# Performance work log

Hardware: AMD Instinct MI355X
Metric: run time of the kernel (lower is better)

The kernel has to match this reference:

```python
import jax, jax.numpy as jnp
from jax import lax

D_MODEL = 1024
BATCH = 4
SEQ = 8192
DEPTH = 1

N_META = 16
HEAD_DIM = 64
SB_HEADS = D_MODEL // (2 * HEAD_DIM)
RW_HEADS = D_MODEL // (2 * HEAD_DIM)
SB_WIDTH = SB_HEADS * HEAD_DIM
RW_WIDTH = RW_HEADS * HEAD_DIM
DECAY_LORA = 64
AAA_LORA = 64
GATE_LORA = 128
RW_SHIFT_WIDTH = 3 * RW_WIDTH + DECAY_LORA + AAA_LORA + GATE_LORA
P_IN = 3 * SB_WIDTH + RW_SHIFT_WIDTH + 2 * D_MODEL
D_FF = -(-8 * D_MODEL // (3 * 256)) * 256
Q_BLOCK = 128
RMS_EPS = 1e-6
GN_EPS = 64e-5


def rms_norm(x, g):
    xf = x.astype(jnp.float32)
    y = xf * lax.rsqrt(jnp.mean(xf * xf, axis=-1, keepdims=True) + RMS_EPS)
    return (y * g.astype(jnp.float32)).astype(x.dtype)


def token_shift(p, mu):
    prev = jnp.pad(p, ((0, 0), (1, 0), (0, 0)))[:, :-1]
    return p + mu * (prev - p)


def sb_block(q_blk, q_pos, k, v):
    T = k.shape[2]
    z = jnp.einsum('bhqd,bhsd->bhqs', q_blk, k).astype(jnp.float32) * (HEAD_DIM ** -0.5)
    visible = jnp.arange(T)[None, :] < q_pos[:, None]
    neg_log_1m_beta = jnp.where(visible, jax.nn.softplus(z), 0.0)
    between = lax.cumsum(neg_log_1m_beta, axis=3, reverse=True) - neg_log_1m_beta
    weights = jnp.where(visible, jnp.exp(jax.nn.log_sigmoid(z) - between), 0.0)
    return jnp.einsum('bhqs,bhsd->bhqd', weights.astype(v.dtype), v)


def stick_breaking_attention(q, k, v):
    B, T, _ = q.shape
    S = T - N_META
    nb = S // Q_BLOCK
    to_heads = lambda t: t.reshape(B, T, SB_HEADS, HEAD_DIM).transpose(0, 2, 1, 3)
    q, k, v = to_heads(q), to_heads(k), to_heads(v)
    lead = sb_block(q[:, :, :N_META], jnp.arange(N_META), k, v)
    qb = q[:, :, N_META:].reshape(B, SB_HEADS, nb, Q_BLOCK, HEAD_DIM).transpose(2, 0, 1, 3, 4)
    starts = N_META + Q_BLOCK * jnp.arange(nb)
    body = lambda args: sb_block(args[0], args[1] + jnp.arange(Q_BLOCK), k, v)
    out = lax.map(body, (qb, starts))
    out = out.transpose(1, 2, 0, 3, 4).reshape(B, SB_HEADS, S, HEAD_DIM)
    o = jnp.concatenate([lead, out], axis=2)
    return o.transpose(0, 2, 1, 3).reshape(B, T, SB_WIDTH)


def rwkv7_scan(r, decay, k, v, kk, a):
    B, T, H, N = r.shape

    def step(S, inp):
        r_t, w_t, k_t, v_t, kk_t, a_t = inp
        sa = jnp.einsum('bhvk,bhk->bhv', S, -kk_t)
        S = (S * w_t[:, :, None, :] + sa[..., None] * (kk_t * a_t)[:, :, None, :]
             + v_t[..., None] * k_t[:, :, None, :])
        y = jnp.einsum('bhvk,bhk->bhv', S, r_t)
        return S, y

    xs = tuple(jnp.moveaxis(t, 1, 0) for t in (r, decay, k, v, kk, a))
    S0 = jnp.zeros((B, H, N, N), jnp.float32)
    _, ys = lax.scan(step, S0, xs)
    return jnp.moveaxis(ys, 0, 1)


def rwkv7_time_mix(r, k, v, xw, xa, xg, decay_up, decay_base, aaa_up, aaa_base, gate_up,
                   k_k, k_a, r_k, ln_gain, ln_bias):
    B, T, _ = r.shape
    f32 = jnp.float32
    heads = lambda t: t.astype(f32).reshape(B, T, RW_HEADS, HEAD_DIM)
    w_log = -jax.nn.softplus(-(decay_base + jnp.tanh(xw) @ decay_up)) - 0.5
    decay = jnp.exp(-jnp.exp(w_log.astype(f32)))
    a = jax.nn.sigmoid(aaa_base + xa @ aaa_up)
    g = jax.nn.sigmoid(xg) @ gate_up
    kk = heads(k * k_k)
    kk = kk / jnp.maximum(jnp.sqrt(jnp.sum(kk * kk, axis=-1, keepdims=True)), 1e-12)
    k = k * (1.0 + (a - 1.0) * k_a)
    rh, kh, vh, ah = heads(r), heads(k), heads(v), heads(a)
    y = rwkv7_scan(rh, heads(decay), kh, vh, kk, ah)
    mu = jnp.mean(y, axis=-1, keepdims=True)
    var = jnp.mean(jnp.square(y - mu), axis=-1, keepdims=True)
    y = ((y - mu) * lax.rsqrt(var + GN_EPS)).reshape(B, T, RW_WIDTH)
    y = y * ln_gain.astype(f32) + ln_bias.astype(f32)
    bonus = jnp.sum(rh * kh * r_k.astype(f32), axis=-1, keepdims=True) * vh
    y = (y + bonus.reshape(B, T, RW_WIDTH)) * g.astype(f32)
    return y.astype(r.dtype)


def setup_inputs(seed: int = 0) -> dict:
    key = jax.random.key(seed)
    ks = jax.random.split(key, 26)
    nrm = lambda k, shape, s: jax.random.normal(k, shape, jnp.float32) * s
    L = DEPTH
    return {
        'x': nrm(ks[0], (BATCH, SEQ, D_MODEL), 1.0),
        'meta_tokens': nrm(ks[1], (N_META, D_MODEL), 1.0),
        'norm_mix_pre': 1.0 + nrm(ks[2], (L, D_MODEL), 0.05),
        'norm_mix_post': 1.0 + nrm(ks[3], (L, D_MODEL), 0.05),
        'w_in': nrm(ks[4], (L, D_MODEL, P_IN), D_MODEL ** -0.5),
        'rw_shift_mu': jax.random.uniform(ks[5], (L, RW_SHIFT_WIDTH), jnp.float32),
        'rw_decay_up': nrm(ks[6], (L, DECAY_LORA, RW_WIDTH), 0.5 * DECAY_LORA ** -0.5),
        'rw_decay_base': jax.random.uniform(ks[7], (L, RW_WIDTH), jnp.float32, -6.0, -1.0),
        'rw_aaa_up': nrm(ks[8], (L, AAA_LORA, RW_WIDTH), AAA_LORA ** -0.5),
        'rw_aaa_base': nrm(ks[9], (L, RW_WIDTH), 0.1),
        'rw_gate_up': nrm(ks[10], (L, GATE_LORA, RW_WIDTH), GATE_LORA ** -0.5),
        'rw_k_k': 0.85 + nrm(ks[11], (L, RW_WIDTH), 0.1),
        'rw_k_a': 1.0 + nrm(ks[12], (L, RW_WIDTH), 0.1),
        'rw_r_k': nrm(ks[13], (L, RW_HEADS, HEAD_DIM), 0.1),
        'rw_ln_gain': 1.0 + nrm(ks[14], (L, RW_WIDTH), 0.05),
        'rw_ln_bias': nrm(ks[15], (L, RW_WIDTH), 0.02),
        'w_branch_sb': nrm(ks[16], (L, SB_WIDTH, D_MODEL), SB_WIDTH ** -0.5),
        'w_branch_rw': nrm(ks[17], (L, RW_WIDTH, D_MODEL), RW_WIDTH ** -0.5),
        'w_out': nrm(ks[18], (L, D_MODEL, D_MODEL), D_MODEL ** -0.5),
        'norm_ffn_pre': 1.0 + nrm(ks[19], (L, D_MODEL), 0.05),
        'norm_ffn_post': 1.0 + nrm(ks[20], (L, D_MODEL), 0.05),
        'w_ffn_gate': nrm(ks[21], (L, D_MODEL, D_FF), D_MODEL ** -0.5),
        'w_ffn_up': nrm(ks[22], (L, D_MODEL, D_FF), D_MODEL ** -0.5),
        'w_ffn_down': nrm(ks[23], (L, D_FF, D_MODEL), D_FF ** -0.5),
    }


def reference(x, meta_tokens, norm_mix_pre, norm_mix_post, w_in, rw_shift_mu, rw_decay_up,
              rw_decay_base, rw_aaa_up, rw_aaa_base, rw_gate_up, rw_k_k, rw_k_a, rw_r_k,
              rw_ln_gain, rw_ln_bias, w_branch_sb, w_branch_rw, w_out, norm_ffn_pre,
              norm_ffn_post, w_ffn_gate, w_ffn_up, w_ffn_down):
    B = x.shape[0]
    meta = jnp.broadcast_to(meta_tokens[None].astype(x.dtype), (B, N_META, D_MODEL))
    h = jnp.concatenate([meta, x], axis=1)
    cut = [3 * SB_WIDTH, 3 * SB_WIDTH + RW_SHIFT_WIDTH, 3 * SB_WIDTH + RW_SHIFT_WIDTH + D_MODEL]
    rw_cut = [RW_WIDTH, 2 * RW_WIDTH, 3 * RW_WIDTH, 3 * RW_WIDTH + DECAY_LORA,
              3 * RW_WIDTH + DECAY_LORA + AAA_LORA]
    for l in range(DEPTH):
        u = rms_norm(h, norm_mix_pre[l]) @ w_in[l]
        u_sb, u_rw, gate_sb, gate_rw = jnp.split(u, cut, axis=-1)
        sq, sk, sv = jnp.split(u_sb, 3, axis=-1)
        o_sb = stick_breaking_attention(sq, sk, sv)
        u_rw = token_shift(u_rw, rw_shift_mu[l])
        rr, rk, rv, rxw, rxa, rxg = jnp.split(u_rw, rw_cut, axis=-1)
        o_rw = rwkv7_time_mix(rr, rk, rv, rxw, rxa, rxg, rw_decay_up[l], rw_decay_base[l],
                              rw_aaa_up[l], rw_aaa_base[l], rw_gate_up[l], rw_k_k[l], rw_k_a[l],
                              rw_r_k[l], rw_ln_gain[l], rw_ln_bias[l])
        merged = (jax.nn.sigmoid(gate_sb) * (o_sb @ w_branch_sb[l])
                  + jax.nn.sigmoid(gate_rw) * (o_rw @ w_branch_rw[l]))
        h = h + rms_norm(merged @ w_out[l], norm_mix_post[l])
        f = rms_norm(h, norm_ffn_pre[l])
        f = (jax.nn.silu(f @ w_ffn_gate[l]) * (f @ w_ffn_up[l])) @ w_ffn_down[l]
        h = h + rms_norm(f, norm_ffn_post[l])
    return h[:, N_META:]
```

## Files before the change

### kernel.hip

```cpp
#include <hip/hip_runtime.h>
#include <hip/hip_cooperative_groups.h>
#include <cstdio>
#include <cstdint>
#include <type_traits>
namespace cg = cooperative_groups;

#ifndef MULTI_LAUNCH
#define MULTI_LAUNCH 0
#endif

typedef unsigned short bf16_t;
typedef short bf16x8 __attribute__((ext_vector_type(8)));
typedef float f32x4 __attribute__((ext_vector_type(4)));
typedef float f32x2 __attribute__((ext_vector_type(2)));
typedef unsigned u32x2 __attribute__((ext_vector_type(2)));
typedef unsigned u32x4 __attribute__((ext_vector_type(4)));
typedef _Float16 h16x2 __attribute__((ext_vector_type(2)));
typedef _Float16 h16x4 __attribute__((ext_vector_type(4)));
typedef _Float16 h16x8 __attribute__((ext_vector_type(8)));

constexpr int D = 1024, NB = 4, SEQ = 8192, NMETA = 16, T = SEQ + NMETA, TP = 8320, MP = NB * TP, MS = NB * SEQ;
constexpr int PIN = 5376, DFF = 2816, NH = 8, RWS = 1792;
constexpr float RMS_EPS = 1e-6f, GN_EPS = 64e-5f;

// ... 343 lines not shown
    const int ntn = N / 128, kb = tile / ntn, nb = tile % ntn, k0 = kb * 64, n0 = nb * 128, tid = threadIdx.x;
    f32x4 v[4];
#pragma unroll
    for (int i = 0; i < 4; ++i) { const int idx = tid + 512 * i, kk = idx >> 5, n4 = idx & 31; v[i] = *(const f32x4*)(src + (size_t)(k0 + kk) * N + n0 + n4 * 4); }
#pragma unroll
    for (int i = 0; i < 4; ++i) { const int idx = tid + 512 * i, kk = idx >> 5, n4 = idx & 31;
#pragma unroll
        for (int c = 0; c < 4; ++c) scr[kk * 129 + n4 * 4 + c] = v[i][c]; }
    __syncthreads();
#pragma unroll
    for (int i = 0; i < 2; ++i) {
        const int o = tid + 512 * i, n = o >> 3, kc = (o & 7) * 8;
        u32x4 w;
        w.x = pk_bf16(scr[(kc + 0) * 129 + n], scr[(kc + 1) * 129 + n]); w.y = pk_bf16(scr[(kc + 2) * 129 + n], scr[(kc + 3) * 129 + n]);
        w.z = pk_bf16(scr[(kc + 4) * 129 + n], scr[(kc + 5) * 129 + n]); w.w = pk_bf16(scr[(kc + 6) * 129 + n], scr[(kc + 7) * 129 + n]);
        const int f = n0 + n;
        const int drow = mode == 0 ? f : ((f >> 7) * 256 + (mode == 2 ? 128 : 0) + (f & 127));
        *(u32x4*)(dst + (size_t)drow * ldd + koff + k0 + kc) = w;
    }
    __syncthreads();
}

__device__ __forceinline__ void phase0(const Params& p) {
    unsigned char* ws = p.ws;
    if (blockIdx.x == 0 && threadIdx.x < 64) ((unsigned*)(ws + WS_CTL))[threadIdx.x] = 0u;
    constexpr int J0 = 16 * 42, J1 = 8 * 8, J3 = 16 * 8, J4 = 16 * 22, J6 = 44 * 8, J7 = 4, J9 = 8;
    constexpr int NT = J0 + 2 * J1 + J3 + 2 * J4 + J6 + 2 * J7 + J9;
    constexpr int NR = MP / 32;
    for (int it = blockIdx.x; it < NT + NR; it += gridDim.x) {
        if (it >= NR) {
            int r = it - NR;
            if (r < J0) { transpose_tile(p.in[4], D, PIN, (bf16_t*)(ws + WS_WIN), D, 0, 0, r); continue; } r -= J0;
            if (r < J1) { transpose_tile(p.in[16], 512, D, (bf16_t*)(ws + WS_WSB), 512, 0, 0, r); continue; } r -= J1;
            if (r < J1) { transpose_tile(p.in[17], 512, D, (bf16_t*)(ws + WS_WRW), 512, 0, 0, r); continue; } r -= J1;
            if (r < J3) { transpose_tile(p.in[18], D, D, (bf16_t*)(ws + WS_WOUT), D, 0, 0, r); continue; } r -= J3;
            if (r < J4) { transpose_tile(p.in[21], D, DFF, (bf16_t*)(ws + WS_WGU), D, 0, 1, r); continue; } r -= J4;
            if (r < J4) { transpose_tile(p.in[22], D, DFF, (bf16_t*)(ws + WS_WGU), D, 0, 2, r); continue; } r -= J4;
            if (r < J6) { transpose_tile(p.in[23], DFF, D, (bf16_t*)(ws + WS_WD), DFF, 0, 0, r); continue; } r -= J6;
            if (r < J7) { transpose_tile(p.in[6], 64, 512, (bf16_t*)(ws + WS_WL), 256, 0, 0, r); continue; } r -= J7;
            if (r < J7) { transpose_tile(p.in[8], 64, 512, (bf16_t*)(ws + WS_WL), 256, 64, 0, r); continue; } r -= J7;
            transpose_tile(p.in[10], 128, 512, (bf16_t*)(ws + WS_WL), 256, 128, 0, r);
        } else {
            const int lane = threadIdx.x & 63, row0 = it * 32 + (threadIdx.x >> 6) * 4;
            f32x4 v[4][4];
#pragma unroll
            for (int r = 0; r < 4; ++r) {
                const int row = row0 + r, b = row / TP, t = row - b * TP;
                const float* src = t < NMETA ? p.in[1] + (size_t)t * D : p.in[0] + ((size_t)b * SEQ + (t < T ? t - NMETA : 0)) * D;
#pragma unroll
                for (int j = 0; j < 4; ++j) v[r][j] = *(const f32x4*)(src + 4 * lane + 256 * j);
            }
            f32x4 g[4];
#pragma unroll
            for (int j = 0; j < 4; ++j) g[j] = *(const f32x4*)(p.in[2] + 4 * lane + 256 * j);
#pragma unroll
            for (int r = 0; r < 4; ++r) {
                const int row = row0 + r, b = row / TP, t = row - b * TP;
                float ss = 0.f;
#pragma unroll
                for (int j = 0; j < 4; ++j) ss += (v[r][j][0] * v[r][j][0] + v[r][j][1] * v[r][j][1]) + (v[r][j][2] * v[r][j][2] + v[r][j][3] * v[r][j][3]);
                const float rs = t < T ? rsqrtf(wave_sum(ss) * (1.0f / D) + RMS_EPS) : 0.f;
                bf16_t* orow = (bf16_t*)(ws + O_A0) + (size_t)row * D;
#pragma unroll
                for (int j = 0; j < 4; ++j) {
                    u32x2 w; w.x = pk_bf16(v[r][j][0] * rs * g[j][0], v[r][j][1] * rs * g[j][1]); w.y = pk_bf16(v[r][j][2] * rs * g[j][2], v[r][j][3] * rs * g[j][3]);
                    *(u32x2*)(orow + 4 * lane + 256 * j) = w;
                }
            }
        }
    }
}

__device__ __forceinline__ void phase1(const Params& p) {
    unsigned char* ws = p.ws;
    EpiInProj<false> epi{(bf16_t*)(ws + R_QKV), (_Float16*)(ws + R_URW), (bf16_t*)p.out};
    gemm_phase((const bf16_t*)(ws + O_A0), (const bf16_t*)(ws + WS_WIN), D, MP / BM, 7, epi, (int)gridDim.x, (int)blockIdx.x, 0, 6);
}

constexpr int SI_R = 0, SI_W = 1, SI_K = 2, SI_V = 3, SI_KK = 4, SI_B = 5;
constexpr int ALD = 264;
constexpr int P2_WLS = 64 * ALD * 2;
constexpr int P2_MU = P2_WLS;
constexpr int P2_AL = P2_MU + 1024;
__device__ __forceinline__ void phase2_main(const Params& p) {
    unsigned char* ws = p.ws;
    const int tid = threadIdx.x, wave = tid >> 6, lane = tid & 63, fr = lane & 15, fq = lane >> 4;
    const int h = blockIdx.x & 7, nslot = (gridDim.x >> 3) * 8, slot = (blockIdx.x >> 3) * 8 + wave;
    const _Float16* urw = (const _Float16*)(ws + R_URW);
    const float* mu = p.in[5];
    bf16_t* WLs = (bf16_t*)smem;
    float* mus = (float*)(smem + P2_MU);
    bf16_t* Al = (bf16_t*)(smem + P2_AL) + wave * (16 * ALD);
    __syncthreads();
    {
        const bf16_t* WL = (const bf16_t*)(ws + WS_WL) + (size_t)h * 64 * 256;
#pragma unroll
        for (int i = 0; i < 4; ++i) { const int idx = tid + 512 * i, row = idx >> 5, c16 = idx & 31; *(u32x4*)(WLs + row * ALD + c16 * 8) = *(const u32x4*)(WL + row * 256 + c16 * 8); }
        if (tid < 256) mus[tid] = mu[1536 + tid];
    }
    __syncthreads();
    if (blockIdx.x >= nslot) return;
    _Float16* SI = (_Float16*)(ws + R_SI);
    bf16_t* G = (bf16_t*)(ws + R_G);
    constexpr size_t SIE = (size_t)MP * 512;
#pragma unroll 1
    for (int g = slot; g < NB * 514; g += nslot) {
        const int ub = g / 514, ui = g - ub * 514, row0 = ub * TP + ui * 16;
        {
            const int half = lane >> 5, pc = (lane & 31) * 8;
            const float sA = pc < 64 ? 2.f : 1.f, sC = pc < 64 ? -1.f : 0.f;
            const bool lin = pc >= 64 && pc < 128;
            const f32x4 mA = *(const f32x4*)(mu + 1536 + pc), mB = *(const f32x4*)(mu + 1536 + pc + 4);
            h16x8 c[8], pv[8];
#pragma unroll
            for (int q = 0; q < 8; ++q) {
                const int rowa = row0 + 2 * q + half, ta = rowa % TP;
                const _Float16* cur = urw + (size_t)rowa * RWS + 1536 + pc;
                c[q] = *(const h16x8*)cur;
                pv[q] = *(const h16x8*)(ta > 0 ? cur - RWS : cur);
            }
#pragma unroll
            for (int q = 0; q < 8; ++q) {
                const int ta = (row0 + 2 * q + half) % TP;
                float o[8];
#pragma unroll
                for (int e = 0; e < 8; ++e) {
                    const float cf = (float)c[q][e], pf = ta > 0 ? (float)pv[q][e] : 0.f;
                    const float xs = cf + (e < 4 ? mA[e & 3] : mB[e & 3]) * (pf - cf);
                    const float sg = __builtin_amdgcn_rcpf(1.0f + __expf(-sA * xs));
                    o[e] = lin ? xs : sA * sg + sC;
                }
                u32x4 w; w.x = pk_bf16(o[0], o[1]); w.y = pk_bf16(o[2], o[3]); w.z = pk_bf16(o[4], o[5]); w.w = pk_bf16(o[6], o[7]);
                *(u32x4*)(Al + (2 * q + half) * ALD + pc) = w;
            }
        }
        asm volatile("s_waitcnt lgkmcnt(0)" ::: "memory");
        __builtin_amdgcn_wave_barrier();
        f32x4 acc[4];
        auto lora = [&](auto kbeg_c, auto ksteps_c) {
            constexpr int kbeg = decltype(kbeg_c)::value, ksteps = decltype(ksteps_c)::value;
#pragma unroll
            for (int n = 0; n < 4; ++n) acc[n] = (f32x4){0.f, 0.f, 0.f, 0.f};
#pragma unroll
            for (int ks = 0; ks < ksteps; ++ks) {
                const bf16x8 af = *(const bf16x8*)(Al + fr * ALD + kbeg + ks * 32 + fq * 8);
#pragma unroll
                for (int n = 0; n < 4; ++n) {
                    const bf16x8 wf = *(const bf16x8*)(WLs + (n * 16 + fr) * ALD + kbeg + ks * 32 + fq * 8);
                    acc[n] = __builtin_amdgcn_mfma_f32_16x16x32_bf16(wf, af, acc[n], 0, 0, 0);
                }
            }
        };
        const int row = row0 + fr, b = row / TP, t = row - b * TP;
        const size_t base = ((size_t)(b * NH + h) * TP + t) * 64;
        const _Float16* ur = urw + (size_t)row * RWS;
        const size_t pb = base + fq * 16;
        lora(std::integral_constant<int, 0>{}, std::integral_constant<int, 2>{});
        {
            h16x8 wo[2];
#pragma unroll
            for (int n = 0; n < 4; ++n) {
                const f32x4 db = *(const f32x4*)(p.in[7] + h * 64 + n * 16 + fq * 4);
#pragma unroll
                for (int j = 0; j < 4; ++j) {
                    const float wl = -softplusf_(-(db[j] + acc[n][j])) - 0.5f;
                    const float e = __expf(wl);
                    wo[n >> 1][(n & 1) * 4 + j] = (_Float16)(1.0f - __expf(-e));
                }
            }
            *(h16x8*)(SI + SI_W * SIE + pb) = wo[0]; *(h16x8*)(SI + SI_W * SIE + pb + 8) = wo[1];
        }
        lora(std::integral_constant<int, 64>{}, std::integral_constant<int, 2>{});
        {
            const _Float16* up = ur + h * 64 + fq * 16;
            const _Float16* upp = t > 0 ? up - RWS : up;
            h16x8 kc[2], rc[2], vc[2], kp[2], rp[2], vp[2];
#pragma unroll
            for (int i = 0; i < 2; ++i) {
                rc[i] = *(const h16x8*)(up + i * 8); kc[i] = *(const h16x8*)(up + 512 + i * 8); vc[i] = *(const h16x8*)(up + 1024 + i * 8);
                rp[i] = *(const h16x8*)(upp + i * 8); kp[i] = *(const h16x8*)(upp + 512 + i * 8); vp[i] = *(const h16x8*)(upp + 1024 + i * 8);
            }
            float kv[4][4], av[4][4], kkr[4][4]; float ss = 0.f;
            h16x8 ro[2];
#pragma unroll
            for (int n = 0; n < 4; ++n) {
                const int c = n * 16 + fq * 4, c512 = h * 64 + c;
                const f32x4 muk = *(const f32x4*)(mu + 512 + c512), mur = *(const f32x4*)(mu + c512), muv = *(const f32x4*)(mu + 1024 + c512);
                const f32x4 ab = *(const f32x4*)(p.in[9] + c512), kkw = *(const f32x4*)(p.in[11] + c512);
                h16x4 vo;
#pragma unroll
                for (int j = 0; j < 4; ++j) {
                    const int i = n >> 1, e = (n & 1) * 4 + j;
                    const float kcf = (float)kc[i][e], kpf = t > 0 ? (float)kp[i][e] : 0.f;
                    const float rcf = (float)rc[i][e], rpf = t > 0 ? (float)rp[i][e] : 0.f;
                    const float vcf = (float)vc[i][e], vpf = t > 0 ? (float)vp[i][e] : 0.f;
                    kv[n][j] = kcf + muk[j] * (kpf - kcf);
                    ro[i][e] = (_Float16)(rcf + mur[j] * (rpf - rcf));
                    vo[j] = (_Float16)(vcf + muv[j] * (vpf - vcf));
                    av[n][j] = sigmoidf_(ab[j] + acc[n][j]);
                    kkr[n][j] = kv[n][j] * kkw[j];
                    ss += kkr[n][j] * kkr[n][j];
                }
                *(h16x4*)(SI + SI_V * SIE + base + c) = vo;
            }
            *(h16x8*)(SI + SI_R * SIE + pb) = ro[0]; *(h16x8*)(SI + SI_R * SIE + pb + 8) = ro[1];
            ss += __shfl_xor(ss, 16); ss += __shfl_xor(ss, 32);
            const float inv = fminf(__builtin_amdgcn_rsqf(ss), 1e12f);
            h16x8 ko[2], kko[2], bo[2];
#pragma unroll
            for (int n = 0; n < 4; ++n) {
                const f32x4 ka = *(const f32x4*)(p.in[12] + h * 64 + n * 16 + fq * 4);
#pragma unroll
                for (int j = 0; j < 4; ++j) {
                    const int i = n >> 1, e = (n & 1) * 4 + j;
                    const float kk = kkr[n][j] * inv;
                    ko[i][e] = (_Float16)(kv[n][j] * (1.0f + (av[n][j] - 1.0f) * ka[j]));
                    kko[i][e] = (_Float16)kk;
                    bo[i][e] = (_Float16)(kk * av[n][j]);
                }
            }
#pragma unroll
            for (int i = 0; i < 2; ++i) {
                *(h16x8*)(SI + SI_K * SIE + pb + i * 8) = ko[i]; *(h16x8*)(SI + SI_KK * SIE + pb + i * 8) = kko[i]; *(h16x8*)(SI + SI_B * SIE + pb + i * 8) = bo[i];
            }
        }
        lora(std::integral_constant<int, 128>{}, std::integral_constant<int, 4>{});
        {
            u32x4 g0, g1;
            g0.x = pk_bf16(acc[0][0], acc[0][1]); g0.y = pk_bf16(acc[0][2], acc[0][3]); g0.z = pk_bf16(acc[1][0], acc[1][1]); g0.w = pk_bf16(acc[1][2], acc[1][3]);
            g1.x = pk_bf16(acc[2][0], acc[2][1]); g1.y = pk_bf16(acc[2][2], acc[2][3]); g1.z = pk_bf16(acc[3][0], acc[3][1]); g1.w = pk_bf16(acc[3][2], acc[3][3]);
            *(u32x4*)(G + pb) = g0; *(u32x4*)(G + pb + 8) = g1;
        }
        asm volatile("s_waitcnt lgkmcnt(0)" ::: "memory");
        __builtin_amdgcn_wave_barrier();
    }
}
__device__ __forceinline__ void phase2_kmax(const Params& p, int item) {
    unsigned char* ws = p.ws;
    const int bh = item >> 2, qr = item & 3, tid = threadIdx.x;
    float* red = (float*)(smem + P2_AL + 8 * 16 * ALD * 2);
    float ss = 0.f;
    for (int t = qr * 2052 + tid; t < (qr + 1) * 2052; t += 512) {
        const bf16_t* kr = (const bf16_t*)(ws + R_QKV) + QKV_ONE / 2 + ((size_t)bh * TP + t) * 64;
        float s1 = 0.f;
#pragma unroll
        for (int q = 0; q < 8; ++q) {
            const u32x4 v = *(const u32x4*)(kr + q * 8);
#pragma unroll
            for (int e = 0; e < 4; ++e) { const float lo = __uint_as_float(v[e] << 16), hi = __uint_as_float(v[e] & 0xffff0000u); s1 += lo * lo + hi * hi; }
        }
        ss = fmaxf(ss, s1);
    }
#pragma unroll
    for (int o = 1; o < 64; o <<= 1) ss = fmaxf(ss, __shfl_xor(ss, o));
    __syncthreads();
    if ((tid & 63) == 0) red[tid >> 6] = ss;
    __syncthreads();
    if (tid == 0) {
        float m = red[0];
#pragma unroll
        for (int w = 1; w < 8; ++w) m = fmaxf(m, red[w]);
        ((float*)(ws + WS_CTL))[16 + item] = m;
    }
}
__device__ __forceinline__ void phase2(const Params& p) {
    phase2_main(p);
}

constexpr int SC_TC = 32, SC_NC = (T + SC_TC - 1) / SC_TC;
constexpr int SC_ARR = SC_TC * 64;
constexpr int SC_VOFF = 5 * SC_ARR, SC_COFF = SC_VOFF + SC_TC * 16;
constexpr int SC_BUF = (SC_COFF + SC_TC) * 4;
constexpr int SC_YOFF = 2 * SC_BUF, SC_YBUF = SC_TC * 16 * 4;
__device__ __forceinline__ float dot4(const f32x4& a, const f32x4& b) {
    f32x2 t = __builtin_shufflevector(a, a, 0, 1) * __builtin_shufflevector(b, b, 0, 1);
    t = __builtin_shufflevector(a, a, 2, 3) * __builtin_shufflevector(b, b, 2, 3) + t;
    return t[0] + t[1];
}
__device__ __forceinline__ void reduce16x2(float& a, float& b) {
    a += dppf<0xB1>(a); b += dppf<0xB1>(b); a += dppf<0x4E>(a); b += dppf<0x4E>(b);
    a += dppf<0x141>(a); b += dppf<0x141>(b); a += dppf<0x140>(a); b += dppf<0x140>(b);
}
__device__ __forceinline__ void scan_unit(const Params& p, int unit) {
    unsigned char* ws = p.ws;
    const int bh = unit >> 2, vr0 = (unit & 3) * 16, tid = threadIdx.x, wave = tid >> 6, lane = tid & 63;
    const _Float16* SI = (const _Float16*)(ws + R_SI);
    constexpr size_t SIE = (size_t)MP * 512;
    bf16_t* Y = (bf16_t*)(ws + O_Y);
    const size_t hb = (size_t)bh * TP * 64;
    __syncthreads();
    if (wave >= 4) {
        const int i = tid - 256, ip = i >= 8 ? i - 8 : i;
        const int arrs[5] = {SI_R, SI_W, SI_K, SI_KK, SI_B};
        u32x4 rg[5], rp[3]; unsigned rv;
        auto issue = [&](int c) {
            const size_t off = hb + (size_t)c * SC_TC * 64;
#pragma unroll
            for (int a = 0; a < 5; ++a) rg[a] = *(const u32x4*)(SI + arrs[a] * SIE + off + i * 8);
            rp[0] = *(const u32x4*)(SI + SI_W * SIE + off + ip * 8);
            rp[1] = *(const u32x4*)(SI + SI_K * SIE + off + ip * 8);
            rp[2] = *(const u32x4*)(SI + SI_B * SIE + off + ip * 8);
            rv = *(const unsigned*)(SI + SI_V * SIE + off + (i >> 3) * 64 + vr0 + (i & 7) * 2);
        };
        auto commit = [&](int bufi) {
            float* buf = (float*)(smem + bufi * SC_BUF);
            float f[5][8];
#pragma unroll
            for (int a = 0; a < 5; ++a) {
                const h16x8 hv = __builtin_bit_cast(h16x8, rg[a]);
#pragma unroll
                for (int e = 0; e < 8; ++e) f[a][e] = (float)hv[e];
            }
            const bool odd = (i >> 3) & 1;
            float ckk = 0.f, cbk = 0.f;
            {
                const h16x8 pw = __builtin_bit_cast(h16x8, rp[0]), pk = __builtin_bit_cast(h16x8, rp[1]), pb = __builtin_bit_cast(h16x8, rp[2]);
#pragma unroll
                for (int e = 0; e < 8; ++e) {
                    const float kk2 = f[3][e];
                    ckk += (float)pk[e] * kk2; cbk += (float)pb[e] * kk2;
                    if (odd) f[3][e] = (1.0f - (float)pw[e]) * kk2;
                }
            }
            ckk += dppf<0xB1>(ckk); cbk += dppf<0xB1>(cbk); ckk += dppf<0x4E>(ckk); cbk += dppf<0x4E>(cbk); ckk += dppf<0x141>(ckk); cbk += dppf<0x141>(cbk);
#pragma unroll
            for (int a = 0; a < 5; ++a) {
                f32x4 lo, hi;
#pragma unroll
                for (int e = 0; e < 4; ++e) { lo[e] = f[a][e]; hi[e] = f[a][4 + e]; }
                if (a == 1) { lo = 1.0f - lo; hi = 1.0f - hi; }
                if (a == 4) { lo = -lo; hi = -hi; }
                *(f32x4*)(buf + a * SC_ARR + i * 8) = lo; *(f32x4*)(buf + a * SC_ARR + i * 8 + 4) = hi;
            }
            const h16x2 v2 = __builtin_bit_cast(h16x2, rv);
            f32x2 vf; vf[0] = (float)v2[0]; vf[1] = (float)v2[1];
            *(f32x2*)(buf + SC_VOFF + (i >> 3) * 16 + (i & 7) * 2) = vf;
            if (odd && (i & 7) == 0) { f32x2 cf; cf[0] = ckk; cf[1] = cbk; *(f32x2*)(buf + SC_COFF + (i >> 4) * 2) = cf; }
        };
        auto yout = [&](int c) {
            const float* yb = (const float*)(smem + SC_YOFF + (c & 1) * SC_YBUF);
            const f32x2 v = *(const f32x2*)(yb + (i >> 3) * 16 + (i & 7) * 2);
            *(unsigned*)(Y + hb + (size_t)(c * SC_TC + (i >> 3)) * 64 + vr0 + (i & 7) * 2) = pk_bf16(v[0], v[1]);
        };
        issue(0); commit(0); issue(1);
        __syncthreads();
        for (int c = 0; c < SC_NC; ++c) {
            if (c > 0) yout(c - 1);
            if (c + 1 < SC_NC) commit((c + 1) & 1);
            if (c + 2 < SC_NC) issue(c + 2);
            __syncthreads();
        }
        yout(SC_NC - 1);
    } else {
        const int rl = wave * 4 + (lane >> 4), sub = lane & 15;
        const bool odd_lane = lane & 1; const int yoff = (lane & 1) * 16 + rl;
        f32x4 S = {0.f, 0.f, 0.f, 0.f};
        __builtin_amdgcn_s_setprio(3);
        __syncthreads();
        for (int c = 0; c < SC_NC; ++c) {
            const float* buf = (const float*)(smem + (c & 1) * SC_BUF);
            float* yb = (float*)(smem + SC_YOFF + (c & 1) * SC_YBUF);
            const float* bp = buf + sub * 4;
#define SC_LD(arr, s) (*(const f32x4*)(bp + (arr) * SC_ARR + (s) * 64))
            f32x4 r1 = SC_LD(0, 0), w1 = SC_LD(1, 0), k1 = SC_LD(2, 0), q1 = SC_LD(3, 0), n1 = SC_LD(4, 0);
            f32x4 r2 = SC_LD(0, 1), w2 = SC_LD(1, 1), k2 = SC_LD(2, 1), g2 = SC_LD(3, 1), n2 = SC_LD(4, 1);
            float v1 = buf[SC_VOFF + rl], v2 = buf[SC_VOFF + 16 + rl];
            f32x2 cf = *(const f32x2*)(buf + SC_COFF);
#pragma unroll
            for (int pr = 0; pr < SC_TC / 2; ++pr) {
                const int sn = 2 * pr + 2;
                const f32x4 r1n = SC_LD(0, sn), w1n = SC_LD(1, sn), k1n = SC_LD(2, sn), q1n = SC_LD(3, sn), n1n = SC_LD(4, sn);
                const f32x4 r2n = SC_LD(0, sn + 1), w2n = SC_LD(1, sn + 1), k2n = SC_LD(2, sn + 1), g2n = SC_LD(3, sn + 1), n2n = SC_LD(4, sn + 1);
                const float v1n = buf[SC_VOFF + sn * 16 + rl], v2n = buf[SC_VOFF + (sn + 1) * 16 + rl];
                const f32x2 cfn = *(const f32x2*)(buf + SC_COFF + (pr + 1) * 2);
                __builtin_amdgcn_sched_barrier(0x7);
                float d1 = dot4(S, q1), e2 = dot4(S, g2);
                const f32x4 t1 = S * w1 + v1 * k1;
                reduce16x2(d1, e2);
                const float d2 = e2 + v1 * cf[0] - d1 * cf[1];
                const f32x4 S1 = t1 + d1 * n1;
                const f32x4 S2 = (S1 * w2 + v2 * k2) + d2 * n2;
                float y1 = dot4(S1, r1), y2 = dot4(S2, r2);
                y1 += dppf<0xB1>(y1); y2 += dppf<0xB1>(y2);
                float yz = odd_lane ? y2 : y1;
                yz += dppf<0x122>(yz); yz += dppf<0x124>(yz); yz += dppf<0x128>(yz);
                yb[(2 * pr) * 16 + yoff] = yz;
                S = S2;
                r1 = r1n; w1 = w1n; k1 = k1n; q1 = q1n; n1 = n1n; r2 = r2n; w2 = w2n; k2 = k2n; g2 = g2n; n2 = n2n; v1 = v1n; v2 = v2n; cf = cfn;
            }
#undef SC_LD
            __syncthreads();
        }
        __builtin_amdgcn_s_setprio(0);
    }
}

constexpr int KLD = 72;
__device__ __forceinline__ void attn_unit(const Params& p, int unit) {
    unsigned char* ws = p.ws;
    const int qt = unit % 65, bh = unit / 65, b = bh >> 3, h = bh & 7;
    const int tid = threadIdx.x, wave = tid >> 6, lane = tid & 63, fr = lane & 15, fq = lane >> 4;
    const bf16_t* Q = (const bf16_t*)(ws + R_QKV) + (size_t)bh * TP * 64;
    const bf16_t* Kg = Q + QKV_ONE / 2;
    const bf16_t* Vg = Q + QKV_ONE;
    bf16_t* slots = (bf16_t*)smem;
    constexpr int SLOT = 2 * 64 * KLD;
    volatile int* flags = (volatile int*)(smem + 2 * SLOT * 2);
    const int t0 = qt * 128, tq = t0 + wave * 16 + fr;
    bf16x8 qf[2];
    qf[0] = *(const bf16x8*)(Q + (size_t)tq * 64 + fq * 8);
    qf[1] = *(const bf16x8*)(Q + (size_t)tq * 64 + 32 + fq * 8);
    float qs = 0.f;
#pragma unroll
    for (int s = 0; s < 2; ++s)
#pragma unroll
        for (int e = 0; e < 8; ++e) { const float f = bf2f((unsigned short)qf[s][e]); qs += f * f; }
    qs += __shfl_xor(qs, 16); qs += __shfl_xor(qs, 32);
    const f32x4 km4 = *(const f32x4*)((const float*)(ws + WS_CTL) + 16 + bh * 4);
    const float kmax = sqrtf(fmaxf(fmaxf(km4[0], km4[1]), fmaxf(km4[2], km4[3])));
    const float zb = sqrtf(qs) * kmax * 1.0001f + 88.0f;
    float Arow = 0.f;
    f32x4 O[4];
#pragma unroll
    for (int nd = 0; nd < 4; ++nd) O[nd] = (f32x4){0.f, 0.f, 0.f, 0.f};
    const int key = tid >> 3, dc = (tid & 7) * 8, half = wave >> 2;
    auto tile_store = [&](int blk, const u32x4& kv, const u32x4& vv) {
        bf16_t* Ks_ = slots + (blk & 1) * SLOT; bf16_t* Vt_ = Ks_ + 64 * KLD;
        *(u32x4*)(Ks_ + key * KLD + dc) = kv;
#pragma unroll
        for (int e = 0; e < 4; ++e) { Vt_[(dc + 2 * e) * KLD + key] = (bf16_t)(vv[e] & 0xffffu); Vt_[(dc + 2 * e + 1) * KLD + key] = (bf16_t)(vv[e] >> 16); }
    };
    const int ktop = qt * 2 + 1;
    {
        const u32x4 k0 = *(const u32x4*)(Kg + (size_t)(ktop * 64 + key) * 64 + dc), v0 = *(const u32x4*)(Vg + (size_t)(ktop * 64 + key) * 64 + dc);
        __syncthreads();
        tile_store(ktop, k0, v0);
    }
    u32x4 kvv = *(const u32x4*)(Kg + (size_t)((ktop - 1) * 64 + key) * 64 + dc);
    u32x4 vvv = *(const u32x4*)(Vg + (size_t)((ktop - 1) * 64 + key) * 64 + dc);
    for (int kt = ktop; kt >= 0; --kt) {
        const int kb = kt - 1 + half;
        const bool done = __all(Arow > zb) || kb < 0;
        if (lane == 0) flags[wave] = done ? 1 : 0;
        __syncthreads();
        int alld = 1;
#pragma unroll
        for (int w = 0; w < 8; ++w) alld &= flags[w];
        if (alld) break;
        if (kt >= 1) {
            tile_store(kt - 1, kvv, vvv);
            if (kt >= 2) {
                kvv = *(const u32x4*)(Kg + (size_t)((kt - 2) * 64 + key) * 64 + dc);
                vvv = *(const u32x4*)(Vg + (size_t)((kt - 2) * 64 + key) * 64 + dc);
            }
        }
        asm volatile("s_waitcnt lgkmcnt(0)" ::: "memory");
        __builtin_amdgcn_s_barrier();
        if (kb < 0) continue;
        const bf16_t* Ks = slots + (kb & 1) * SLOT; const bf16_t* Vt = Ks + 64 * KLD;
        f32x4 z[4];
#pragma unroll
        for (int n = 0; n < 4; ++n) {
            z[n] = (f32x4){0.f, 0.f, 0.f, 0.f};
#pragma unroll
            for (int s = 0; s < 2; ++s) {
                const bf16x8 kf = *(const bf16x8*)(Ks + (n * 16 + fr) * KLD + s * 32 + fq * 8);
                z[n] = __builtin_amdgcn_mfma_f32_16x16x32_bf16(kf, qf[s], z[n], 0, 0, 0);
            }
        }
        float sp[4][4], lt[4], ex[4], sg[4];
#pragma unroll
        for (int n = 0; n < 4; ++n) {
#pragma unroll
            for (int j = 0; j < 4; ++j) { const int s = kb * 64 + n * 16 + fq * 4 + j; sp[n][j] = s < tq ? softplusf_(z[n][j]) : 0.f; }
            sp[n][2] += sp[n][3]; sp[n][1] += sp[n][2]; sp[n][0] += sp[n][1];
            lt[n] = sp[n][0];
            const float a = __shfl_xor(lt[n], 16), pr = lt[n] + a, c = __shfl_xor(pr, 32);
            ex[n] = fq == 3 ? 0.f : (fq == 2 ? a : (fq == 1 ? c : a + c));
            sg[n] = pr + c;
        }
        float nsuf[4]; nsuf[3] = 0.f; nsuf[2] = sg[3]; nsuf[1] = nsuf[2] + sg[2]; nsuf[0] = nsuf[1] + sg[1];
        float wgt[4][4];
#pragma unroll
        for (int n = 0; n < 4; ++n)
#pragma unroll
            for (int j = 0; j < 4; ++j) {
                const int s = kb * 64 + n * 16 + fq * 4 + j;
                const float C = Arow + nsuf[n] + ex[n] + sp[n][j];
                wgt[n][j] = s < tq ? __expf(z[n][j] - C) : 0.f;
            }
        Arow += nsuf[0] + sg[0];
#pragma unroll
        for (int ks = 0; ks < 2; ++ks) {
            u32x4 pw; pw.x = pk_bf16(wgt[2 * ks][0], wgt[2 * ks][1]); pw.y = pk_bf16(wgt[2 * ks][2], wgt[2 * ks][3]);
            pw.z = pk_bf16(wgt[2 * ks + 1][0], wgt[2 * ks + 1][1]); pw.w = pk_bf16(wgt[2 * ks + 1][2], wgt[2 * ks + 1][3]);
            const bf16x8 pf = __builtin_bit_cast(bf16x8, pw);
#pragma unroll
            for (int nd = 0; nd < 4; ++nd) {
                u32x4 vw;
                const u32x2 v0 = *(const u32x2*)(Vt + (nd * 16 + fr) * KLD + (2 * ks) * 16 + fq * 4);
                const u32x2 v1 = *(const u32x2*)(Vt + (nd * 16 + fr) * KLD + (2 * ks + 1) * 16 + fq * 4);
                vw.x = v0.x; vw.y = v0.y; vw.z = v1.x; vw.w = v1.y;
                O[nd] = __builtin_amdgcn_mfma_f32_16x16x32_bf16(pf, __builtin_bit_cast(bf16x8, vw), O[nd], 0, 0, 0);
            }
        }
    }
    __syncthreads();
    bf16_t* Ot = (bf16_t*)smem;
#pragma unroll
    for (int j = 0; j < 4; ++j)
#pragma unroll
        for (int nd = 0; nd < 4; ++nd) Ot[(wave * 16 + fq * 4 + j) * KLD + nd * 16 + fr] = (bf16_t)(pk_bf16(O[nd][j], 0.f) & 0xffffu);
    __syncthreads();
    bf16_t* osb = (bf16_t*)(ws + O_OSB);
#pragma unroll
    for (int i = 0; i < 2; ++i) {
        const int idx = tid + 512 * i, r = idx >> 3, pc8 = (idx & 7) * 8, t = t0 + r;
        if (t >= NMETA && t < T) *(u32x4*)(osb + (size_t)(b * SEQ + t - NMETA) * 512 + h * 64 + pc8) = *(const u32x4*)(Ot + r * KLD + pc8);
    }
}

constexpr int N_SCAN = 128, N_ATTN = 32 * 65;
__device__ __forceinline__ void sub_barrier(unsigned* ctr, unsigned target, bool arrive) {
    asm volatile("s_waitcnt vmcnt(0)" ::: "memory");
    __syncthreads();
    if (threadIdx.x == 0) {
        if (arrive) { __builtin_amdgcn_fence(__ATOMIC_RELEASE, "agent"); asm volatile("s_waitcnt vmcnt(0)" ::: "memory"); (void)xb_add(ctr, 1u); }
        unsigned sp = 0u;
        while (xb_ld(ctr) < target) { __builtin_amdgcn_s_sleep(2); if (++sp > (1u << 22)) break; }
        __builtin_amdgcn_fence(__ATOMIC_ACQUIRE, "agent");
        asm volatile("s_waitcnt vmcnt(0)" ::: "memory");
    }
    __syncthreads();
}
__device__ __forceinline__ void phase3(const Params& p) {
    unsigned char* ws = p.ws;
    unsigned* ctl = (unsigned*)(ws + WS_CTL);
    const int nother = (int)gridDim.x - N_SCAN;
    if ((int)blockIdx.x < N_SCAN) {
        scan_unit(p, blockIdx.x);
    } else {
        EpiInProj<true> epi{(bf16_t*)(ws + R_QKV), (_Float16*)(ws + R_URW), (bf16_t*)p.out};
        gemm_phase((const bf16_t*)(ws + O_A0), (const bf16_t*)(ws + WS_WIN), D, MP / BM, 14, epi, nother, (int)blockIdx.x - N_SCAN, 6, 7);
        sub_barrier(ctl + 256, (unsigned)nother, true);
        for (int it = (int)blockIdx.x - N_SCAN; it < 128; it += nother) phase2_kmax(p, it);
        sub_barrier(ctl + 320, (unsigned)nother, true);
    }
    sub_barrier(ctl + 320, (unsigned)nother, false);
    volatile int* slot = (volatile int*)(smem + 131072 - 16);
    for (;;) {
        __syncthreads();
        if (threadIdx.x == 0) *slot = (int)atomicAdd(ctl, 1u);
        __syncthreads();
        const int u = *slot;
        if (u >= N_ATTN) break;
        attn_unit(p, u);
    }
}

__device__ __forceinline__ void phase3c(const Params& p) {
    unsigned char* ws = p.ws;
    const _Float16* SI = (const _Float16*)(ws + R_SI);
    constexpr size_t SIE = (size_t)MP * 512;
    const bf16_t* Y = (const bf16_t*)(ws + O_Y);
    const bf16_t* G = (const bf16_t*)(ws + R_G);
    bf16_t* orw = (bf16_t*)(ws + O_ORW);
    const int tid = threadIdx.x, sub = tid & 15;
    constexpr int U = 4;
    for (int it = blockIdx.x; it < 32 * 64; it += gridDim.x) {
        const int bh = it >> 6, c4 = it & 63, b = bh >> 3, h = bh & 7;
        const int c = h * 64 + sub * 4;
        const f32x4 gain = *(const f32x4*)(p.in[14] + c), bias = *(const f32x4*)(p.in[15] + c), rk = *(const f32x4*)(p.in[13] + c);
        u32x2 yb2[U]; f32x4 y[U]; h16x4 r4[U], k4[U], v4[U]; u32x2 g2[U];
#pragma unroll
        for (int u = 0; u < U; ++u) {
            const int t = NMETA + (c4 * U + u) * 32 + (tid >> 4);
            const size_t base = ((size_t)bh * TP + t) * 64 + sub * 4;
            const size_t pbase = ((size_t)bh * TP + t) * 64 + (sub & 3) * 16 + (sub >> 2) * 4;
            yb2[u] = *(const u32x2*)(Y + base);
            r4[u] = *(const h16x4*)(SI + SI_R * SIE + pbase); k4[u] = *(const h16x4*)(SI + SI_K * SIE + pbase); v4[u] = *(const h16x4*)(SI + SI_V * SIE + base);
            g2[u] = *(const u32x2*)(G + pbase);
        }
#pragma unroll
        for (int u = 0; u < U; ++u) {
            const int t = NMETA + (c4 * U + u) * 32 + (tid >> 4);
            y[u][0] = __uint_as_float(yb2[u].x << 16); y[u][1] = __uint_as_float(yb2[u].x & 0xffff0000u); y[u][2] = __uint_as_float(yb2[u].y << 16); y[u][3] = __uint_as_float(yb2[u].y & 0xffff0000u);
            const float mean = reduce16((y[u][0] + y[u][1]) + (y[u][2] + y[u][3])) * (1.0f / 64.0f);
            const f32x4 dy = y[u] - mean;
            const float var = reduce16((dy[0] * dy[0] + dy[1] * dy[1]) + (dy[2] * dy[2] + dy[3] * dy[3])) * (1.0f / 64.0f);
            const float rs = rsqrtf(var + GN_EPS);
            float bs = 0.f;
#pragma unroll
            for (int j = 0; j < 4; ++j) bs += (float)r4[u][j] * (float)k4[u][j] * rk[j];
            bs = reduce16(bs);
            const float gg[4] = {__uint_as_float(g2[u].x << 16), __uint_as_float(g2[u].x & 0xffff0000u), __uint_as_float(g2[u].y << 16), __uint_as_float(g2[u].y & 0xffff0000u)};
            float o[4];
#pragma unroll
            for (int j = 0; j < 4; ++j) o[j] = (dy[j] * rs * gain[j] + bias[j] + bs * (float)v4[u][j]) * gg[j];
            u32x2 w; w.x = pk_bf16(o[0], o[1]); w.y = pk_bf16(o[2], o[3]);
            *(u32x2*)(orw + (size_t)(b * SEQ + t - NMETA) * 512 + c) = w;
        }
    }
}

__device__ __forceinline__ void phase4(const Params& p) {
    unsigned char* ws = p.ws;
    EpiBranch1 e1{(bf16_t*)(ws + O_T1), (const bf16_t*)p.out};
    EpiBranch2 e2{(const bf16_t*)(ws + O_T1), (const bf16_t*)p.out, (bf16_t*)(ws + O_M)};
    gemm_phase((const bf16_t*)(ws + O_OSB), (const bf16_t*)(ws + WS_WSB), 512, MS / BM, D / BM, e1);
    gemm_phase((const bf16_t*)(ws + O_ORW), (const bf16_t*)(ws + WS_WRW), 512, MS / BM, D / BM, e2);
}
__device__ __forceinline__ void phase5(const Params& p) {
    unsigned char* ws = p.ws;
    EpiBf16 e{(bf16_t*)(ws + O_P)};
    gemm_phase((const bf16_t*)(ws + O_M), (const bf16_t*)(ws + WS_WOUT), D, MS / BM, D / BM, e);
}
__device__ __forceinline__ void phase6(const Params& p) {
    unsigned char* ws = p.ws;
    const int lane = threadIdx.x & 63;
    f32x4 g1[4], g2[4];
#pragma unroll
    for (int j = 0; j < 4; ++j) { g1[j] = *(const f32x4*)(p.in[3] + 4 * lane + 256 * j); g2[j] = *(const f32x4*)(p.in[19] + 4 * lane + 256 * j); }
    for (int it = blockIdx.x; it < MS / 16; it += gridDim.x) {
        const int row0 = it * 16 + (threadIdx.x >> 6) * 2;
        f32x4 v[2][4], x[2][4];
#pragma unroll
        for (int r = 0; r < 2; ++r)
#pragma unroll
            for (int j = 0; j < 4; ++j) {
                { const u32x2 pb2 = *(const u32x2*)((const bf16_t*)(ws + O_P) + (size_t)(row0 + r) * D + 4 * lane + 256 * j);
                  v[r][j] = (f32x4){__uint_as_float(pb2.x << 16), __uint_as_float(pb2.x & 0xffff0000u), __uint_as_float(pb2.y << 16), __uint_as_float(pb2.y & 0xffff0000u)}; }
                x[r][j] = *(const f32x4*)(p.in[0] + (size_t)(row0 + r) * D + 4 * lane + 256 * j);
            }
#pragma unroll
        for (int r = 0; r < 2; ++r) {
            const int row = row0 + r;
            float ss = 0.f;
#pragma unroll
            for (int j = 0; j < 4; ++j) ss += (v[r][j][0] * v[r][j][0] + v[r][j][1] * v[r][j][1]) + (v[r][j][2] * v[r][j][2] + v[r][j][3] * v[r][j][3]);
            const float rs = rsqrtf(wave_sum(ss) * (1.0f / D) + RMS_EPS);
            float s2 = 0.f;
#pragma unroll
            for (int j = 0; j < 4; ++j) {
                v[r][j] = x[r][j] + v[r][j] * rs * g1[j];
                *(f32x4*)(p.out + (size_t)row * D + 4 * lane + 256 * j) = v[r][j];
                s2 += (v[r][j][0] * v[r][j][0] + v[r][j][1] * v[r][j][1]) + (v[r][j][2] * v[r][j][2] + v[r][j][3] * v[r][j][3]);
            }
            const float rs2 = rsqrtf(wave_sum(s2) * (1.0f / D) + RMS_EPS);
            bf16_t* fr_ = (bf16_t*)(ws + O_F) + (size_t)row * D;
#pragma unroll
            for (int j = 0; j < 4; ++j) {
                u32x2 w; w.x = pk_bf16(v[r][j][0] * rs2 * g2[j][0], v[r][j][1] * rs2 * g2[j][1]); w.y = pk_bf16(v[r][j][2] * rs2 * g2[j][2], v[r][j][3] * rs2 * g2[j][3]);
                *(u32x2*)(fr_ + 4 * lane + 256 * j) = w;
            }
        }
    }
}
__device__ __forceinline__ void phase7(const Params& p) {
    unsigned char* ws = p.ws;
    EpiGU e{(bf16_t*)(ws + O_ACT)};
    gemm_phase((const bf16_t*)(ws + O_F), (const bf16_t*)(ws + WS_WGU), D, MS / BM, 2 * DFF / BM, e);
}
__device__ __forceinline__ void phase8(const Params& p) {
    unsigned char* ws = p.ws;
    EpiBf16 e{(bf16_t*)(ws + O_DN)};
    gemm_phase((const bf16_t*)(ws + O_ACT), (const bf16_t*)(ws + WS_WD), DFF, MS / BM, D / BM, e);
}
__device__ __forceinline__ void phase9(const Params& p) {
    unsigned char* ws = p.ws;
    const int lane = threadIdx.x & 63;
    f32x4 g[4];
#pragma unroll
    for (int j = 0; j < 4; ++j) g[j] = *(const f32x4*)(p.in[20] + 4 * lane + 256 * j);
    for (int it = blockIdx.x; it < MS / 16; it += gridDim.x) {
        const int row0 = it * 16 + (threadIdx.x >> 6) * 2;
        f32x4 v[2][4], h1[2][4];
#pragma unroll
        for (int r = 0; r < 2; ++r)
#pragma unroll
            for (int j = 0; j < 4; ++j) {
                { const u32x2 db2 = *(const u32x2*)((const bf16_t*)(ws + O_DN) + (size_t)(row0 + r) * D + 4 * lane + 256 * j);
                  v[r][j] = (f32x4){__uint_as_float(db2.x << 16), __uint_as_float(db2.x & 0xffff0000u), __uint_as_float(db2.y << 16), __uint_as_float(db2.y & 0xffff0000u)}; }
                h1[r][j] = *(const f32x4*)(p.out + (size_t)(row0 + r) * D + 4 * lane + 256 * j);
            }
#pragma unroll
        for (int r = 0; r < 2; ++r) {
            float ss = 0.f;
#pragma unroll
            for (int j = 0; j < 4; ++j) ss += (v[r][j][0] * v[r][j][0] + v[r][j][1] * v[r][j][1]) + (v[r][j][2] * v[r][j][2] + v[r][j][3] * v[r][j][3]);
            const float rs = rsqrtf(wave_sum(ss) * (1.0f / D) + RMS_EPS);
#pragma unroll
            for (int j = 0; j < 4; ++j) *(f32x4*)(p.out + (size_t)(row0 + r) * D + 4 * lane + 256 * j) = h1[r][j] + v[r][j] * rs * g[j];
        }
    }
}

constexpr int N_PHASES = 11;
__device__ __forceinline__ void run_phase(const Params& p, int ph) {
    switch (ph) {
        case 0: phase0(p); break;
        case 1: phase1(p); break;
        case 2: phase2(p); break;
        case 3: phase3(p); break;
        case 4: phase3c(p); break;
        case 5: phase4(p); break;
        case 6: phase5(p); break;
        case 7: phase6(p); break;
        case 8: phase7(p); break;
        case 9: phase8(p); break;
        default: phase9(p); break;
    }
}

#if MULTI_LAUNCH
template <int PH> __global__ void __launch_bounds__(512) fwd_phase(Params p) { run_phase(p, PH); }
#else
__global__ void __launch_bounds__(512) fwd_mega(Params p) {
    cg::grid_group grid = cg::this_grid();
    volatile LAS unsigned* st = (volatile LAS unsigned*)(smem + 131072);
    if (threadIdx.x == 0) { st[0] = 0u; st[1] = 0u; }
    __syncthreads();
    const XcdBarrier xb = xcd_barrier_post((unsigned*)(p.ws + WS_BAR), st);
    if (p.out == nullptr) grid.sync();
    phase0(p); xcd_barrier(xb); phase1(p); xcd_barrier(xb); phase2(p); xcd_barrier(xb); phase3(p); xcd_barrier(xb); phase3c(p); xcd_barrier(xb);
    phase4(p); xcd_barrier(xb); phase5(p); xcd_barrier(xb); phase6(p); xcd_barrier(xb); phase7(p); xcd_barrier(xb); phase8(p); xcd_barrier(xb); phase9(p);
}
#endif

extern "C" void kernel_launch(void* const* d_in, const int* in_sizes, int n_in, void* d_out, int out_size, void* d_ws, size_t ws_size, hipStream_t stream) {
    static int grid = 0;
    if (grid == 0) {
        if (n_in != 24 || out_size != MS * D || ws_size < WS_END) { fprintf(stderr, "kernel_launch: unexpected shapes (n_in %d out %d ws %zu need %zu)\n", n_in, out_size, ws_size, (size_t)WS_END); grid = -1; return; }
        int dev = 0, cus = 0, per_cu = 0;
        (void)hipGetDevice(&dev);
// ... 28 lines not shown
```

Measured before the change: 1.861 ms.

## Interleave per-token RWKV scan inputs into one 448-element record

Measured after the change: 1.856 ms. Within noise of the previous version (-0.3%).

```diff
diff --git a/kernel.hip b/kernel.hip
--- a/kernel.hip
+++ b/kernel.hip
@@ -519,7 +519,7 @@
             }
         };
         const int row = row0 + fr, b = row / TP, t = row - b * TP;
-        const size_t base = ((size_t)(b * NH + h) * TP + t) * 64;
+        const size_t base = ((size_t)(b * NH + h) * TP + t) * 448;
         const _Float16* ur = urw + (size_t)row * RWS;
         const size_t pb = base + fq * 16;
         lora(std::integral_constant<int, 0>{}, std::integral_constant<int, 2>{});
@@ -530,12 +530,11 @@
                 const f32x4 db = *(const f32x4*)(p.in[7] + h * 64 + n * 16 + fq * 4);
 #pragma unroll
                 for (int j = 0; j < 4; ++j) {
-                    const float wl = -softplusf_(-(db[j] + acc[n][j])) - 0.5f;
-                    const float e = __expf(wl);
+                    const float e = sigmoidf_(db[j] + acc[n][j]) * 0.60653065971f;
                     wo[n >> 1][(n & 1) * 4 + j] = (_Float16)(1.0f - __expf(-e));
                 }
             }
-            *(h16x8*)(SI + SI_W * SIE + pb) = wo[0]; *(h16x8*)(SI + SI_W * SIE + pb + 8) = wo[1];
+            *(h16x8*)(SI + SI_W * 64 + pb) = wo[0]; *(h16x8*)(SI + SI_W * 64 + pb + 8) = wo[1];
         }
         lora(std::integral_constant<int, 64>{}, std::integral_constant<int, 2>{});
         {
@@ -568,9 +567,9 @@
                     kkr[n][j] = kv[n][j] * kkw[j];
                     ss += kkr[n][j] * kkr[n][j];
                 }
-                *(h16x4*)(SI + SI_V * SIE + base + c) = vo;
-            }
-            *(h16x8*)(SI + SI_R * SIE + pb) = ro[0]; *(h16x8*)(SI + SI_R * SIE + pb + 8) = ro[1];
+                *(h16x4*)(SI + SI_V * 64 + base + c) = vo;
+            }
+            *(h16x8*)(SI + SI_R * 64 + pb) = ro[0]; *(h16x8*)(SI + SI_R * 64 + pb + 8) = ro[1];
             ss += __shfl_xor(ss, 16); ss += __shfl_xor(ss, 32);
             const float inv = fminf(__builtin_amdgcn_rsqf(ss), 1e12f);
             h16x8 ko[2], kko[2], bo[2];
@@ -588,7 +587,7 @@
             }
 #pragma unroll
             for (int i = 0; i < 2; ++i) {
-                *(h16x8*)(SI + SI_K * SIE + pb + i * 8) = ko[i]; *(h16x8*)(SI + SI_KK * SIE + pb + i * 8) = kko[i]; *(h16x8*)(SI + SI_B * SIE + pb + i * 8) = bo[i];
+                *(h16x8*)(SI + SI_K * 64 + pb + i * 8) = ko[i]; *(h16x8*)(SI + SI_KK * 64 + pb + i * 8) = kko[i]; *(h16x8*)(SI + SI_B * 64 + pb + i * 8) = bo[i];
             }
         }
         lora(std::integral_constant<int, 128>{}, std::integral_constant<int, 4>{});
@@ -596,7 +595,7 @@
             u32x4 g0, g1;
             g0.x = pk_bf16(acc[0][0], acc[0][1]); g0.y = pk_bf16(acc[0][2], acc[0][3]); g0.z = pk_bf16(acc[1][0], acc[1][1]); g0.w = pk_bf16(acc[1][2], acc[1][3]);
             g1.x = pk_bf16(acc[2][0], acc[2][1]); g1.y = pk_bf16(acc[2][2], acc[2][3]); g1.z = pk_bf16(acc[3][0], acc[3][1]); g1.w = pk_bf16(acc[3][2], acc[3][3]);
-            *(u32x4*)(G + pb) = g0; *(u32x4*)(G + pb + 8) = g1;
+            *(u32x4*)((bf16_t*)SI + 6 * 64 + pb) = g0; *(u32x4*)((bf16_t*)SI + 6 * 64 + pb + 8) = g1;
         }
         asm volatile("s_waitcnt lgkmcnt(0)" ::: "memory");
         __builtin_amdgcn_wave_barrier();
@@ -661,13 +660,14 @@
         const int arrs[5] = {SI_R, SI_W, SI_K, SI_KK, SI_B};
         u32x4 rg[5], rp[3]; unsigned rv;
         auto issue = [&](int c) {
-            const size_t off = hb + (size_t)c * SC_TC * 64;
-#pragma unroll
-            for (int a = 0; a < 5; ++a) rg[a] = *(const u32x4*)(SI + arrs[a] * SIE + off + i * 8);
-            rp[0] = *(const u32x4*)(SI + SI_W * SIE + off + ip * 8);
-            rp[1] = *(const u32x4*)(SI + SI_K * SIE + off + ip * 8);
-            rp[2] = *(const u32x4*)(SI + SI_B * SIE + off + ip * 8);
-            rv = *(const unsigned*)(SI + SI_V * SIE + off + (i >> 3) * 64 + vr0 + (i & 7) * 2);
+            const size_t off = ((size_t)bh * TP + (size_t)c * SC_TC + (i >> 3)) * 448 + (i & 7) * 8;
+            const size_t offp = i >= 8 ? off - 448 : off;
+#pragma unroll
+            for (int a = 0; a < 5; ++a) rg[a] = *(const u32x4*)(SI + arrs[a] * 64 + off);
+            rp[0] = *(const u32x4*)(SI + SI_W * 64 + offp);
+            rp[1] = *(const u32x4*)(SI + SI_K * 64 + offp);
+            rp[2] = *(const u32x4*)(SI + SI_B * 64 + offp);
+            rv = *(const unsigned*)(SI + SI_V * 64 + off - (i & 7) * 8 + vr0 + (i & 7) * 2);
         };
         auto commit = [&](int bufi) {
             float* buf = (float*)(smem + bufi * SC_BUF);
@@ -943,10 +943,10 @@
         for (int u = 0; u < U; ++u) {
             const int t = NMETA + (c4 * U + u) * 32 + (tid >> 4);
             const size_t base = ((size_t)bh * TP + t) * 64 + sub * 4;
-            const size_t pbase = ((size_t)bh * TP + t) * 64 + (sub & 3) * 16 + (sub >> 2) * 4;
+            const size_t rec = ((size_t)bh * TP + t) * 448, pbase = rec + (sub & 3) * 16 + (sub >> 2) * 4;
             yb2[u] = *(const u32x2*)(Y + base);
-            r4[u] = *(const h16x4*)(SI + SI_R * SIE + pbase); k4[u] = *(const h16x4*)(SI + SI_K * SIE + pbase); v4[u] = *(const h16x4*)(SI + SI_V * SIE + base);
-            g2[u] = *(const u32x2*)(G + pbase);
+            r4[u] = *(const h16x4*)(SI + SI_R * 64 + pbase); k4[u] = *(const h16x4*)(SI + SI_K * 64 + pbase); v4[u] = *(const h16x4*)(SI + SI_V * 64 + rec + sub * 4);
+            g2[u] = *(const u32x2*)((const bf16_t*)SI + 6 * 64 + pbase);
         }
 #pragma unroll
         for (int u = 0; u < U; ++u) {
```
